# Kernel optimization log

Measured on AMD Instinct MI355X. Metric: run time of the kernel, lower is better.

Reference implementation:

```python
import jax
import jax.numpy as jnp
from jax import lax

D_MODEL = 1024
BATCH = 2
SEQ = 8192
DEPTH = 2

GRID_W = 64
CTX_LEN = 256
EPS = 1e-6
D_FF = 4 * D_MODEL
N_MOD = 6

NA_HEADS = 8
NA_HEAD_DIM = D_MODEL // 16
NA_WIDTH = NA_HEADS * NA_HEAD_DIM
NA_KH = 8
NA_KW = 16

LRU_WIDTH = D_MODEL // 2
LRU_HEADS = 8
LRU_BLOCK = LRU_WIDTH // LRU_HEADS
LRU_CONV = 4
LRU_C = 8.0

GLA_HEADS = 4
GLA_DK = D_MODEL // 16
GLA_DV = D_MODEL // 8
GLA_KEY = GLA_HEADS * GLA_DK
GLA_VAL = GLA_HEADS * GLA_DV
GLA_RANK = 16
GLA_TAU = 16.0
GLA_CHUNK = 64

GQA_HEADS = 8
GQA_KV_HEADS = 2
GQA_HEAD_DIM = D_MODEL // 16
GQA_Q = GQA_HEADS * GQA_HEAD_DIM
GQA_KV = GQA_KV_HEADS * GQA_HEAD_DIM
Q_BLOCK = 128
ROPE_THETA = 10000.0

EVEN_IN = 3 * NA_WIDTH + 2 * LRU_WIDTH
EVEN_SPLITS = (NA_WIDTH, 2 * NA_WIDTH, 3 * NA_WIDTH, 3 * NA_WIDTH + LRU_WIDTH)
ODD_IN = 2 * GLA_KEY + 2 * GLA_VAL + 2 * GLA_RANK + GQA_Q + 2 * GQA_KV
ODD_SPLITS = (GLA_KEY, 2 * GLA_KEY, 2 * GLA_KEY + GLA_VAL, 2 * GLA_KEY + 2 * GLA_VAL,
              2 * GLA_KEY + 2 * GLA_VAL + 2 * GLA_RANK,
              2 * GLA_KEY + 2 * GLA_VAL + 2 * GLA_RANK + GQA_Q,
              2 * GLA_KEY + 2 * GLA_VAL + 2 * GLA_RANK + GQA_Q + GQA_KV)


F32 = jnp.float32


def rms_norm(x, w):
    xf = x.astype(F32)
    y = xf * lax.rsqrt(jnp.mean(xf * xf, axis=-1, keepdims=True) + EPS)
    return (y * w.astype(F32)).astype(x.dtype)


def modulate(x, shift, scale):
    return x * (1.0 + scale) + shift


def _split_heads(t, n_heads):
    return t.reshape(*t.shape[:-1], n_heads, t.shape[-1] // n_heads)


def _flip(t, direction):
    return t[:, ::-1] if direction else t


def squared_relu_mlp(u, w1, w2):
    return jnp.square(jax.nn.relu(u @ w1)) @ w2


def _rope_1d(x, pos):
    f = x.shape[-1] // 2
    inv = ROPE_THETA ** (-jnp.arange(f, dtype=F32) / f)
    ang = pos.astype(F32)[:, None] * inv[None, :]
    cos = jnp.cos(ang)[None, :, None, :]
    sin = jnp.sin(ang)[None, :, None, :]
    x1 = x[..., :f].astype(F32)
    x2 = x[..., f:].astype(F32)
    return jnp.concatenate([x1 * cos - x2 * sin, x2 * cos + x1 * sin], axis=-1)


def rope_2d(x, pos_row, pos_col):
    half = x.shape[-1] // 2
    return jnp.concatenate([_rope_1d(x[..., :half], pos_row),
                            _rope_1d(x[..., half:], pos_col)], axis=-1).astype(x.dtype)


def neighbourhood_attention(q_c, k_c, v_c, q_l, k_l, v_l, rpb, need_ctx):
    bsz, s, h, dh = q_l.shape
    rows = s // GRID_W
    kh = min(NA_KH, rows)
    scale = dh ** -0.5
    kg = k_l.reshape(bsz, rows, GRID_W, h, dh)
    vg = v_l.reshape(bsz, rows, GRID_W, h, dh)
    cols = jnp.arange(GRID_W)
    col_start = jnp.clip(cols - NA_KW // 2, 0, GRID_W - NA_KW)
    col_valid = (cols[None, :] >= col_start[:, None]) & (cols[None, :] < col_start[:, None] + NA_KW)
    d_col = jnp.clip(cols[None, :] - cols[:, None], 1 - NA_KW, NA_KW - 1) + (NA_KW - 1)

    def row_block(args):
        q_row, r = args
        start = jnp.clip(r - kh // 2, 0, rows - kh)
        k_rows = lax.dynamic_slice_in_dim(kg, start, kh, axis=1)
        v_rows = lax.dynamic_slice_in_dim(vg, start, kh, axis=1)
        d_row = start + jnp.arange(kh) - r + (NA_KH - 1)
        bias = rpb[:, d_row[None, :, None], d_col[:, None, :]]
        s_loc = jnp.einsum('bwhd,bkvhd->bhwkv', q_row, k_rows).astype(F32) * scale + bias.astype(F32)
        s_loc = jnp.where(col_valid[:, None, :], s_loc, -jnp.inf)
        s_ctx = jnp.einsum('bwhd,bchd->bhwc', q_row, k_c).astype(F32) * scale
        n_loc = kh * GRID_W
        p = jax.nn.softmax(jnp.concatenate([s_loc.reshape(bsz, h, GRID_W, n_loc), s_ctx], axis=-1), axis=-1)
        p = p.astype(v_l.dtype)
        p_loc = p[..., :n_loc].reshape(bsz, h, GRID_W, kh, GRID_W)
        return (jnp.einsum('bhwkv,bkvhd->bwhd', p_loc, v_rows)
                + jnp.einsum('bhwc,bchd->bwhd', p[..., n_loc:], v_c))

    q_rows = jnp.moveaxis(q_l.reshape(bsz, rows, GRID_W, h, dh), 1, 0)
    o = lax.map(row_block, (q_rows, jnp.arange(rows)))
    o_l = jnp.moveaxis(o, 0, 1).reshape(bsz, s, h * dh)
    o_c = None
    if need_ctx:
        sc = jnp.einsum('bqhd,bkhd->bhqk', q_c, k_c).astype(F32) * scale
        pc = jax.nn.softmax(sc, axis=-1).astype(v_c.dtype)
        o_c = jnp.einsum('bhqk,bkhd->bqhd', pc, v_c).reshape(bsz, q_c.shape[1], h * dh)
    return o_c, o_l


def depthwise_conv_centred(x, w, b):
    k, ch = w.shape
    y = lax.conv_general_dilated(x, w[:, None, :].astype(x.dtype), window_strides=(1,),
                                 padding=[(k // 2, k - 1 - k // 2)],
                                 dimension_numbers=('NWC', 'WIO', 'NWC'),
                                 feature_group_count=ch)
    return y + b


def rglru_gates(x, wa, ba, wx, bx, lam):
    bsz, t, ch = x.shape
    xb = x.reshape(bsz, t, LRU_HEADS, LRU_BLOCK)
    r = jax.nn.sigmoid((jnp.einsum('bthi,hij->bthj', xb, wa).reshape(bsz, t, ch) + ba).astype(F32))
    i = jax.nn.sigmoid((jnp.einsum('bthi,hij->bthj', xb, wx).reshape(bsz, t, ch) + bx).astype(F32))
    log_a = -LRU_C * r * jax.nn.softplus(-lam.astype(F32))
    a = jnp.exp(log_a)
    b = jnp.sqrt(-jnp.expm1(2.0 * log_a)) * (i * x.astype(F32))
    return a, b


def linear_recurrence(a, b, h0):
    b = b.at[:, 0].add(a[:, 0] * h0)

    def combine(left, right):
        a_l, b_l = left
        a_r, b_r = right
        return a_l * a_r, a_r * b_l + b_r

    _, h = lax.associative_scan(combine, (a, b), axis=1)
    return h


def rglru_mixer(x_c, g_c, x_l, g_l, conv_w, conv_b, wa, ba, wx, bx, lam, need_ctx):
    xc = depthwise_conv_centred(x_c, conv_w, conv_b)
    xl = depthwise_conv_centred(x_l, conv_w, conv_b)
    bsz = x_l.shape[0]
    ys_c, ys_l = [], []
    for d in range(2):
        a_c, b_c = rglru_gates(_flip(xc, d), wa[d], ba[d], wx[d], bx[d], lam[d])
        h_c = linear_recurrence(a_c, b_c, jnp.zeros((bsz, LRU_WIDTH), F32))
        a_l, b_l = rglru_gates(_flip(xl, d), wa[d], ba[d], wx[d], bx[d], lam[d])
        h_l = linear_recurrence(a_l, b_l, h_c[:, -1])
        ys_c.append(_flip(h_c, d))
        ys_l.append(_flip(h_l, d))
    out_l = (ys_l[0] + ys_l[1]).astype(x_l.dtype) * jax.nn.gelu(g_l)
    out_c = (ys_c[0] + ys_c[1]).astype(x_c.dtype) * jax.nn.gelu(g_c) if need_ctx else None
    return out_c, out_l


def even_mixer(u_c, u_l, w_in, rpb, conv_w, conv_b, wa, ba, wx, bx, lam, w_out, need_ctx):
    qc, kc, vc, xc, gc = jnp.split(u_c @ w_in, EVEN_SPLITS, axis=-1)
    ql, kl, vl, xl, gl = jnp.split(u_l @ w_in, EVEN_SPLITS, axis=-1)
    hs = lambda t: _split_heads(t, NA_HEADS)
    na_c, na_l = neighbourhood_attention(hs(qc), hs(kc), hs(vc), hs(ql), hs(kl), hs(vl), rpb, need_ctx)
    lru_c, lru_l = rglru_mixer(xc, gc, xl, gl, conv_w, conv_b, wa, ba, wx, bx, lam, need_ctx)
    y_l = jnp.concatenate([na_l, lru_l], axis=-1) @ w_out
    y_c = jnp.concatenate([na_c, lru_c], axis=-1) @ w_out if need_ctx else None
    return y_c, y_l


def gla_chunked(q, k, v, log_a, s0):
    bsz, t, h, dk = q.shape
    dv = v.shape[-1]
    n = t // GLA_CHUNK
    rs = lambda z: z.reshape(bsz, n, GLA_CHUNK, h, z.shape[-1]).transpose(1, 0, 3, 2, 4)
    q, k, v, g = rs(q), rs(k), rs(v), rs(log_a)
    b = jnp.cumsum(g, axis=3)
    b_last = b[..., -1:, :]
    q_in = q * jnp.exp(b)
    k_in = k * jnp.exp(-b)
    mask = jnp.tril(jnp.ones((GLA_CHUNK, GLA_CHUNK), dtype=bool))
    att = jnp.where(mask, jnp.einsum('nbhtd,nbhsd->nbhts', q_in, k_in), 0.0)
    o_intra = jnp.einsum('nbhts,nbhsv->nbhtv', att, v)
    u = jnp.einsum('nbhsd,nbhsv->nbhdv', k * jnp.exp(b_last - b), v)
    decay = jnp.exp(b_last[..., 0, :])

    def step(state, inp):
        dec, u_c = inp
        return dec[..., None] * state + u_c, state

    s_final, s_prev = lax.scan(step, s0, (decay, u))
    o = o_intra + jnp.einsum('nbhtd,nbhdv->nbhtv', q_in, s_prev)
    return o.transpose(1, 0, 3, 2, 4).reshape(bsz, t, h, dv), s_final


def gla_mixer(zc, zl, wa2, ba, norm_w, need_ctx):
    def prep(z, d):
        q, k, v, _, lr = z
        qf = _split_heads(q, GLA_HEADS).astype(F32) * (GLA_DK ** -0.5)
        kf = _split_heads(k, GLA_HEADS).astype(F32)
        vf = _split_heads(v, GLA_HEADS).astype(F32)
        lr_d = lr[..., d * GLA_RANK:(d + 1) * GLA_RANK]
        log_a = jax.nn.log_sigmoid((lr_d @ wa2[d] + ba[d]).astype(F32)) / GLA_TAU
        log_a = _split_heads(log_a, GLA_HEADS)
        return _flip(qf, d), _flip(kf, d), _flip(vf, d), _flip(log_a, d)

    bsz = zl[0].shape[0]
    outs_c, outs_l = [], []
    for d in range(2):
        s0 = jnp.zeros((bsz, GLA_HEADS, GLA_DK, GLA_DV), F32)
        o_c, s_ctx = gla_chunked(*prep(zc, d), s0)
        o_l, _ = gla_chunked(*prep(zl, d), s_ctx)
        outs_c.append(_flip(o_c, d))
        outs_l.append(_flip(o_l, d))

    def finish(o, gate):
        o = rms_norm(o.astype(gate.dtype), norm_w) * jax.nn.silu(_split_heads(gate, GLA_HEADS))
        return o.reshape(*o.shape[:-2], GLA_VAL)

    y_l = finish(outs_l[0] + outs_l[1], zl[3])
    y_c = finish(outs_c[0] + outs_c[1], zc[3]) if need_ctx else None
    return y_c, y_l


def gqa_mixer(zc, zl, q_norm_w, k_norm_w, pos_row, pos_col, need_ctx):
    group = GQA_HEADS // GQA_KV_HEADS
    scale = GQA_HEAD_DIM ** -0.5

    def heads(z):
        q, k, v = z
        q = rms_norm(_split_heads(q, GQA_HEADS), q_norm_w)
        k = rms_norm(_split_heads(k, GQA_KV_HEADS), k_norm_w)
        return q, k, _split_heads(v, GQA_KV_HEADS)

    qc, kc, vc = heads(zc)
    ql, kl, vl = heads(zl)
    ql = rope_2d(ql, pos_row, pos_col)
    kl = rope_2d(kl, pos_row, pos_col)
    bsz, s = ql.shape[:2]
    k_all = jnp.concatenate([kc, kl], axis=1)
    v_all = jnp.concatenate([vc, vl], axis=1)
# ... rest of the reference not shown
```

## Files before the change

kernel.hip:

```cpp
#include <hip/hip_runtime.h>
#include <hip/hip_cooperative_groups.h>
#include <hip/hip_fp16.h>
#include <cstdio>
#include <cstdint>
namespace cg = cooperative_groups;

#ifndef MEGA
#define MEGA 1
#endif
#ifndef REPMASK
#define REPMASK 0
#endif

typedef unsigned short bf16_t;
typedef short bf16x8 __attribute__((ext_vector_type(8)));
typedef short s16x4 __attribute__((ext_vector_type(4)));
typedef float f32x4 __attribute__((ext_vector_type(4)));
typedef float f32x16 __attribute__((ext_vector_type(16)));
typedef unsigned u32x4 __attribute__((ext_vector_type(4)));
typedef unsigned u32x2 __attribute__((ext_vector_type(2)));

constexpr int DM = 1024, NB = 2, SEQ = 8192, CTX = 256, PP = SEQ + CTX, NR = NB * PP;
constexpr float EPS = 1e-6f;
constexpr float LOG2E = 1.4426950408889634f;
constexpr int HALF_LDS = 71680;
constexpr int LDS_BYTES = 2 * HALF_LDS;
#define VT ((int)(threadIdx.x & 255))
#define VB ((int)(blockIdx.x * 2 + (threadIdx.x >> 8)))
#define NVB ((int)(gridDim.x * 2))
constexpr int NPHASE = 21;

constexpr size_t WS_WFF1 = 0;
constexpr size_t WS_WFF2 = WS_WFF1 + 2ull * 4096 * 1024 * 2;
constexpr size_t WS_WINE = WS_WFF2 + 2ull * 4096 * 1024 * 2;
constexpr size_t WS_WOUTE = WS_WINE + 2560ull * 1024 * 2;
constexpr size_t WS_WINO = WS_WOUTE + 1024ull * 1024 * 2;
constexpr size_t WS_WOUTO = WS_WINO + 2560ull * 1024 * 2;
constexpr size_t WS_WLRU = WS_WOUTO + 1024ull * 1024 * 2;
constexpr size_t WS_MOD = WS_WLRU + 2048ull * 64 * 2;
constexpr size_t WS_ROPE = WS_MOD + 2ull * 3 * 6144 * 4;
constexpr size_t WS_HC = WS_ROPE + 128ull * 16 * 8;
constexpr size_t WS_U = WS_HC + 512ull * 1024 * 4;
constexpr size_t WS_REG = WS_U + (size_t)NR * 1024 * 2;
constexpr size_t R0_Q = WS_REG;
constexpr size_t R0_K = R0_Q + (size_t)NR * 512 * 2;
constexpr size_t R0_VT = R0_K + (size_t)NR * 512 * 2;
constexpr size_t R0_XL = R0_VT + (size_t)NR * 512 * 2;
constexpr size_t R0_GG = R0_XL + (size_t)NR * 512 * 2;
constexpr size_t R0_XC = R0_GG + (size_t)NR * 512 * 2;
constexpr size_t R0_AB = R0_XC + (size_t)NR * 512 * 2;
constexpr size_t R0_SUM = R0_AB + 2ull * NR * 512 * 4;
constexpr size_t R0_END = R0_SUM + 2ull * 2 * 132 * 512 * 8;
constexpr size_t R_FF = WS_REG;
constexpr size_t RFF_END = R_FF + (size_t)NR * 4096 * 2;
constexpr size_t R1_GQ = WS_REG;
constexpr size_t R1_GK = R1_GQ + (size_t)NR * 256 * 2;
constexpr size_t R1_GV = R1_GK + (size_t)NR * 256 * 2;
constexpr size_t R1_GG = R1_GV + (size_t)NR * 512 * 2;
constexpr size_t R1_LR = R1_GG + (size_t)NR * 512 * 2;
constexpr size_t R1_QG = R1_LR + (size_t)NR * 32 * 4;
constexpr size_t R1_KG = R1_QG + (size_t)NR * 512 * 2;
constexpr size_t R1_VTG = R1_KG + (size_t)NR * 128 * 2;
constexpr size_t R1_UC = R1_VTG + (size_t)NR * 128 * 2;
constexpr size_t R1_DEC = R1_UC + 16ull * 132 * 8192 * 4;
constexpr size_t R1_END = R1_DEC + 16ull * 132 * 64 * 4;
constexpr size_t WS_BAR = 268435456ull - 16384ull;
constexpr size_t WS_NEED0 = (R0_END > RFF_END ? (R0_END > R1_END ? R0_END : R1_END) : (RFF_END > R1_END ? RFF_END : R1_END));
static_assert(WS_NEED0 <= WS_BAR, "workspace overlay runs into the barrier words");
constexpr size_t WS_NEED = 268435456ull;

struct Params {
    const float *x, *c, *ctx, *c_ctx, *norm1_w, *norm2_w, *w_mod, *b_mod, *w_ff1, *w_ff2;
    const float *w_in_even, *na_rpb, *lru_conv_w, *lru_conv_b, *lru_wa, *lru_ba, *lru_wx, *lru_bx, *lru_lambda, *w_out_even;
    const float *w_in_odd, *gla_wa2, *gla_ba, *gla_norm_w, *gqa_q_norm_w, *gqa_k_norm_w, *w_out_odd, *final_norm_w;
    float* out;
    unsigned char* ws;
    int ph_lo, ph_hi;
};

__device__ __forceinline__ unsigned f2bf(float f) { unsigned u = __float_as_uint(f); u += 0x7fffu + ((u >> 16) & 1u); return u >> 16; }
typedef float f32x2_t __attribute__((ext_vector_type(2)));
typedef __bf16 bf16x2_t __attribute__((ext_vector_type(2)));
__device__ __forceinline__ unsigned pack2(float a, float b) { const f32x2_t v = {a, b}; const bf16x2_t r = __builtin_convertvector(v, bf16x2_t); return __builtin_bit_cast(unsigned, r); }
__device__ __forceinline__ float bf2f(unsigned h) { return __uint_as_float(h << 16); }
__device__ __forceinline__ float bflo(unsigned w) { return __uint_as_float(w << 16); }
__device__ __forceinline__ float bfhi(unsigned w) { return __uint_as_float(w & 0xffff0000u); }
__device__ __forceinline__ float sigmoidf_(float z) { return 1.f / (1.f + __expf(-z)); }
__device__ __forceinline__ float wave_sum(float v) {
#pragma unroll
    for (int o = 32; o > 0; o >>= 1) v += __shfl_xor(v, o);
    return v;
}
__device__ __forceinline__ int clampi(int v, int lo, int hi) { return v < lo ? lo : (v > hi ? hi : v); }

__host__ __device__ __forceinline__ int phys2log(int P) { const int t = P >> 8, q = P & 255, bj = q >> 7, wc = (q >> 5) & 3, r = q & 31; return (t << 8) + 64 * wc + 32 * bj + r; }
__device__ __forceinline__ void tr_job(float* tile, const float* __restrict__ src, int Nsrc, bf16_t* __restrict__ dst, int K, int Ndst, int mode) {
    const int tid = VT;
    const int nkt = K >> 6, ntiles = (Ndst >> 6) * nkt;
    for (int t = VB; t < ntiles; t += NVB) {
        const int n0 = (t / nkt) << 6, k0 = (t % nkt) << 6;
        __syncthreads();
        {
            const int n = tid & 63; const int nn = phys2log(n0 + n); bool valid = true; int on = nn;
            if (mode == 1) { if (nn >= 2336) valid = false; else if (nn >= 2304) on = nn - 2304 + 1536; else if (nn >= 1536) on = nn + 32; }
#pragma unroll
            for (int i = 0; i < 16; ++i) { const int k = i * 4 + (tid >> 6); tile[k * 65 + n] = valid ? src[(size_t)(k0 + k) * Nsrc + on] : 0.f; }
        }
        __syncthreads();
        {
            const int n = tid >> 2, kq = (tid & 3) * 16; unsigned w[8];
#pragma unroll
            for (int j = 0; j < 8; ++j) w[j] = pack2(tile[(kq + 2 * j) * 65 + n], tile[(kq + 2 * j + 1) * 65 + n]);
            u32x4* d = (u32x4*)(dst + (size_t)(n0 + n) * K + k0 + kq);
            d[0] = (u32x4){w[0], w[1], w[2], w[3]}; d[1] = (u32x4){w[4], w[5], w[6], w[7]};
        }
    }
}

__device__ __forceinline__ void phase_prologue(const Params& p, char* smem) {
    const int tid = VT, bid = VB, nblk = NVB;
    unsigned char* ws = p.ws;
    {
        float* sv = (float*)smem; float* red = sv + 3072; float* MOD = (float*)(ws + WS_MOD);
        for (int i = tid; i < 3072; i += 256) { const int j = i >> 10, k = i & 1023; const float v = j < 2 ? p.c[j * 1024 + k] : p.c_ctx[k]; sv[i] = v / (1.f + __expf(-v)); }
        __syncthreads();
        for (int it = bid; it < 192; it += nblk) {
            const int l = it / 96, n0 = (it % 96) * 64, col = tid & 63, kg = tid >> 6;
            const float* w = p.w_mod + (size_t)l * 1024 * 6144 + n0 + col;
            float a0 = 0.f, a1 = 0.f, a2 = 0.f;
#pragma unroll 8
            for (int k = kg * 256; k < kg * 256 + 256; ++k) { const float wv = w[(size_t)k * 6144]; a0 += sv[k] * wv; a1 += sv[1024 + k] * wv; a2 += sv[2048 + k] * wv; }
            red[(kg * 3 + 0) * 64 + col] = a0; red[(kg * 3 + 1) * 64 + col] = a1; red[(kg * 3 + 2) * 64 + col] = a2;
            __syncthreads();
            if (tid < 192) { const int j = tid >> 6, cc = tid & 63;
                const float s = red[(0 * 3 + j) * 64 + cc] + red[(1 * 3 + j) * 64 + cc] + red[(2 * 3 + j) * 64 + cc] + red[(3 * 3 + j) * 64 + cc];
                MOD[(l * 3 + j) * 6144 + n0 + cc] = s + p.b_mod[l * 6144 + n0 + cc]; }
            __syncthreads();
        }
    }
    {
        const int gt = bid * 256 + tid, gn = nblk * 256;
        float2* rope = (float2*)(ws + WS_ROPE);
        for (int i = gt; i < 2048; i += gn) { const int pos = i >> 4, f = i & 15; const float inv = powf(10000.f, -(float)f / 16.f); const float ang = (float)pos * inv; float s, c; sincosf(ang, &s, &c); rope[i] = make_float2(c, s); }
        bf16_t* wl = (bf16_t*)(ws + WS_WLRU);
        for (int i = gt; i < 2048 * 64; i += gn) { const int n = i >> 6, k = i & 63; const int h = n >> 8, d = (n >> 7) & 1, j = (n & 127) >> 1, g = n & 1;
            const float* W = g ? p.lru_wx : p.lru_wa; wl[i] = (bf16_t)f2bf(W[(((size_t)(d * 8 + h) * 64 + k) * 64) + j]); }
    }
    float* tile = (float*)smem;
    for (int l = 0; l < 2; ++l) {
        tr_job(tile, p.w_ff1 + (size_t)l * 1024 * 4096, 4096, (bf16_t*)(ws + WS_WFF1) + (size_t)l * 4096 * 1024, 1024, 4096, 0);
        tr_job(tile, p.w_ff2 + (size_t)l * 4096 * 1024, 1024, (bf16_t*)(ws + WS_WFF2) + (size_t)l * 4096 * 1024, 4096, 1024, 0);
    }
    tr_job(tile, p.w_in_even, 2560, (bf16_t*)(ws + WS_WINE), 1024, 2560, 0);
    tr_job(tile, p.w_out_even, 1024, (bf16_t*)(ws + WS_WOUTE), 1024, 1024, 0);
    tr_job(tile, p.w_in_odd, 2336, (bf16_t*)(ws + WS_WINO), 1024, 2560, 1);
    tr_job(tile, p.w_out_odd, 1024, (bf16_t*)(ws + WS_WOUTO), 1024, 1024, 0);
}

__device__ __forceinline__ void phase_ln(const float* __restrict__ srcL, const float* __restrict__ srcC, const float* __restrict__ nw, const float* __restrict__ mod, int sh_slot, int sc_slot, bool latent_only, bf16_t* __restrict__ U) {
    const int lane = VT & 63, gw = VB * 4 + (VT >> 6), nwt = NVB * 4;
    const int nrows = latent_only ? NB * SEQ : NR;
    for (int idx = gw; idx < nrows; idx += nwt) {
        int b, pi; if (latent_only) { b = idx >> 13; pi = 256 + (idx & 8191); } else { b = idx / PP; pi = idx - b * PP; }
        const int R = b * PP + pi; const bool isc = pi < 256; const int ms = isc ? 2 : b;
        const float* src = isc ? srcC + (size_t)(b * 256 + pi) * 1024 : srcL + (size_t)(b * 8192 + pi - 256) * 1024;
        f32x4 v[4]; float ss = 0.f;
#pragma unroll
        for (int i = 0; i < 4; ++i) { v[i] = *(const f32x4*)(src + i * 256 + lane * 4); ss += v[i][0] * v[i][0] + v[i][1] * v[i][1] + v[i][2] * v[i][2] + v[i][3] * v[i][3]; }
        ss = wave_sum(ss);
        const float rstd = rsqrtf(ss * (1.f / 1024.f) + EPS);
        const float* sh = mod + ms * 6144 + sh_slot * 1024; const float* sc = mod + ms * 6144 + sc_slot * 1024;
#pragma unroll
        for (int i = 0; i < 4; ++i) { const int n = i * 256 + lane * 4;
            const f32x4 w4 = *(const f32x4*)(nw + n), s4 = *(const f32x4*)(sc + n), h4 = *(const f32x4*)(sh + n);
            const f32x4 y = v[i] * rstd * w4 * (s4 + 1.f) + h4;
            *(u32x2*)(U + (size_t)R * 1024 + n) = (u32x2){pack2(y[0], y[1]), pack2(y[2], y[3])}; }
// ... 86 lines not shown
};
__device__ __forceinline__ float gelu_tanh(float x) { const float u = 0.7978845608028654f * (x + 0.044715f * x * x * x); const float t = 1.f - 2.f / (1.f + __expf(2.f * u)); return 0.5f * x * (1.f + t); }
struct EpiInEven {
    bf16_t *Qn, *Kn, *VTn, *XL, *GG;
    __device__ __forceinline__ void operator()(const f32x4 (&acc)[4][4], int Rb, int nb, int lane) const {
        const int lr = lane & 15, lq = lane >> 4;
#pragma unroll
        for (int mi = 0; mi < 4; ++mi) { const int R = Rb + mi * 16 + lr; const int b = R / PP, pi = R - b * PP;
#pragma unroll
            for (int ni = 0; ni < 4; ++ni) { const int n = nb + ni * 16 + lq * 4; const f32x4 a = acc[mi][ni];
                if (n < 512) *(u32x2*)(Qn + (size_t)R * 512 + n) = (u32x2){pack2(a[0] * (0.125f * LOG2E), a[1] * (0.125f * LOG2E)), pack2(a[2] * (0.125f * LOG2E), a[3] * (0.125f * LOG2E))};
                else if (n < 1024) *(u32x2*)(Kn + (size_t)R * 512 + (n - 512)) = (u32x2){pack2(a[0], a[1]), pack2(a[2], a[3])};
                else if (n < 1536) { const int hh = (n - 1024) >> 6, d0 = (n - 1024) & 63; bf16_t* vp = VTn + ((size_t)((b * 8 + hh) * 64 + d0)) * PP + pi;
#pragma unroll
                    for (int e = 0; e < 4; ++e) vp[(size_t)e * PP] = (bf16_t)f2bf(a[e]); }
                else if (n < 2048) *(u32x2*)(XL + (size_t)R * 512 + (n - 1536)) = (u32x2){pack2(a[0], a[1]), pack2(a[2], a[3])};
                else *(u32x2*)(GG + (size_t)R * 512 + (n - 2048)) = (u32x2){pack2(gelu_tanh(a[0]), gelu_tanh(a[1])), pack2(gelu_tanh(a[2]), gelu_tanh(a[3]))};
            } }
    }
};
struct EpiLru {
    const bf16_t* XC; __half2* AB; const float *ba, *bx, *lam;
    __device__ __forceinline__ void operator()(const f32x4 (&acc)[4][4], int Rb, int nb, int lane) const {
        const int lr = lane & 15, lq = lane >> 4;
        const int h = nb >> 8, d = (nb >> 7) & 1, colb = nb & 127;
#pragma unroll
        for (int mi = 0; mi < 4; ++mi) { const int R = Rb + mi * 16 + lr;
#pragma unroll
            for (int ni = 0; ni < 4; ++ni) { const int j0 = (colb + ni * 16 + lq * 4) >> 1; const int c = h * 64 + j0; __half2 o[2];
#pragma unroll
                for (int e2 = 0; e2 < 2; ++e2) { const int cc = c + e2;
                    const float za = acc[mi][ni][2 * e2] + ba[d * 512 + cc], zx = acc[mi][ni][2 * e2 + 1] + bx[d * 512 + cc];
                    const float r = sigmoidf_(za), ig = sigmoidf_(zx);
                    const float sp = log1pf(__expf(-lam[d * 512 + cc]));
                    const float la = -8.f * r * sp;
                    const float xv = bf2f(XC[(size_t)R * 512 + cc]);
                    const float bb = sqrtf(fmaxf(-expm1f(2.f * la), 0.f)) * ig * xv;
                    o[e2] = __floats2half2_rn(la, bb); }
                __half2* dst = AB + ((size_t)d * NR + R) * 512 + c; dst[0] = o[0]; dst[1] = o[1]; } }
    }
};
struct EpiInOdd {
    bf16_t *Gq, *Gk, *Gv, *Gg, *Qg, *Kg, *VTg; float* LR; const float *qnw, *knw; const float2* rope;
    __device__ __forceinline__ void operator()(const f32x4 (&acc)[4][4], int Rb, int nb, int lane) const {
        const int lr = lane & 15, lq = lane >> 4;
        if (nb < 1536) {
#pragma unroll
            for (int mi = 0; mi < 4; ++mi) { const int R = Rb + mi * 16 + lr;
#pragma unroll
                for (int ni = 0; ni < 4; ++ni) { const int n = nb + ni * 16 + lq * 4; const f32x4 a = acc[mi][ni];
                    if (n < 256) *(u32x2*)(Gq + (size_t)R * 256 + n) = (u32x2){pack2(a[0], a[1]), pack2(a[2], a[3])};
                    else if (n < 512) *(u32x2*)(Gk + (size_t)R * 256 + (n - 256)) = (u32x2){pack2(a[0], a[1]), pack2(a[2], a[3])};
                    else if (n < 1024) *(u32x2*)(Gv + (size_t)R * 512 + (n - 512)) = (u32x2){pack2(a[0], a[1]), pack2(a[2], a[3])};
                    else { f32x4 s;
#pragma unroll
                        for (int e = 0; e < 4; ++e) s[e] = a[e] * sigmoidf_(a[e]);
                        *(u32x2*)(Gg + (size_t)R * 512 + (n - 1024)) = (u32x2){pack2(s[0], s[1]), pack2(s[2], s[3])}; } } }
        } else if (nb < 2176) {
            const bool isq = nb < 2048; const float* nwp = isq ? qnw : knw;
#pragma unroll
            for (int mi = 0; mi < 4; ++mi) { const int R = Rb + mi * 16 + lr; const int b = R / PP, pi = R - b * PP;
                float ss = 0.f;
#pragma unroll
                for (int ni = 0; ni < 4; ++ni)
#pragma unroll
                    for (int e = 0; e < 4; ++e) ss += acc[mi][ni][e] * acc[mi][ni][e];
                ss += __shfl_xor(ss, 16); ss += __shfl_xor(ss, 32);
                const float rstd = rsqrtf(ss * (1.f / 64.f) + EPS);
                f32x4 y[4];
#pragma unroll
// ... 143 lines not shown
        float a[8];
        { const f32x4 b0 = *(const f32x4*)(p.lru_conv_b + c8), b1 = *(const f32x4*)(p.lru_conv_b + c8 + 4); a[0] = b0[0]; a[1] = b0[1]; a[2] = b0[2]; a[3] = b0[3]; a[4] = b1[0]; a[5] = b1[1]; a[6] = b1[2]; a[7] = b1[3]; }
#pragma unroll
        for (int j = 0; j < 4; ++j) { const int pj = pi + j - 2;
            if (pj >= lo && pj < hi) { const u32x4 xv = *(const u32x4*)(XL + (size_t)(b * PP + pj) * 512 + c8);
                const f32x4 w0 = *(const f32x4*)(p.lru_conv_w + j * 512 + c8), w1 = *(const f32x4*)(p.lru_conv_w + j * 512 + c8 + 4);
                a[0] += w0[0] * bflo(xv[0]); a[1] += w0[1] * bfhi(xv[0]); a[2] += w0[2] * bflo(xv[1]); a[3] += w0[3] * bfhi(xv[1]);
                a[4] += w1[0] * bflo(xv[2]); a[5] += w1[1] * bfhi(xv[2]); a[6] += w1[2] * bflo(xv[3]); a[7] += w1[3] * bfhi(xv[3]); } }
        *(u32x4*)(XC + (size_t)R * 512 + c8) = (u32x4){pack2(a[0], a[1]), pack2(a[2], a[3]), pack2(a[4], a[5]), pack2(a[6], a[7])};
    }
}

__device__ __forceinline__ void phase_scan1(const Params& p) {
    const __half2* AB = (const __half2*)(p.ws + R0_AB); float2* SUM = (float2*)(p.ws + R0_SUM);
    for (int it = VB; it < 1056; it += NVB) {
        const int cgp = it & 1, tc = (it >> 1) % 132, db = (it >> 1) / 132, b = db & 1, d = db >> 1;
        const int c = cgp * 256 + VT;
        const __half2* ab = AB + ((size_t)d * NR + (size_t)b * PP + tc * 64) * 512 + c;
        float h = 0.f, ap = 0.f;
#pragma unroll 8
        for (int s = 0; s < 64; ++s) { const int tt = d ? 63 - s : s; const __half2 v = ab[(size_t)tt * 512]; const float la = __low2float(v), bb = __high2float(v); h = __expf(la) * h + bb; ap += la; }
        SUM[((size_t)(d * 2 + b) * 132 + tc) * 512 + c] = make_float2(__expf(ap), h);
    }
}
__device__ __forceinline__ void phase_scan2(const Params& p) {
    const __half2* AB = (const __half2*)(p.ws + R0_AB); const float2* SUM = (const float2*)(p.ws + R0_SUM);
    const bf16_t* GG = (const bf16_t*)(p.ws + R0_GG); bf16_t* MO = (bf16_t*)(p.ws + WS_U);
    for (int it = VB; it < 528; it += NVB) {
        const int cgp = it & 1, tc = (it >> 1) % 132, b = (it >> 1) / 132;
        const int c = cgp * 256 + VT; const size_t R0 = (size_t)b * PP + tc * 64;
        float hf[64];
        {
            float h = 0.f; const float2* sm = SUM + ((size_t)(0 * 2 + b) * 132) * 512 + c;
            for (int jj = 0; jj < tc; ++jj) { const float2 s = sm[(size_t)jj * 512]; h = s.x * h + s.y; }
            const __half2* ab = AB + ((size_t)0 * NR + R0) * 512 + c;
#pragma unroll
            for (int s = 0; s < 64; ++s) { const __half2 v = ab[(size_t)s * 512]; h = __expf(__low2float(v)) * h + __high2float(v); hf[s] = h; }
        }
        {
            const int j = tc < 4 ? 3 - tc : 135 - tc;
            float h = 0.f; const float2* sm = SUM + ((size_t)(1 * 2 + b) * 132) * 512 + c;
            for (int jj = 0; jj < j; ++jj) { const int tcj = jj < 4 ? 3 - jj : 135 - jj; const float2 s = sm[(size_t)tcj * 512]; h = s.x * h + s.y; }
            const __half2* ab = AB + ((size_t)1 * NR + R0) * 512 + c;
#pragma unroll
            for (int s = 0; s < 64; ++s) { const int tt = 63 - s; const __half2 v = ab[(size_t)tt * 512]; h = __expf(__low2float(v)) * h + __high2float(v);
                const float g = bf2f(GG[(R0 + tt) * 512 + c]);
                MO[(R0 + tt) * 1024 + 512 + c] = (bf16_t)f2bf((hf[tt] + h) * g); }
        }
    }
}

__device__ __forceinline__ void gla_gates(const Params& p, float* gs, const float* __restrict__ LR, size_t R0, int d, int h) {
    const int tid = VT, dk = tid & 63, tg = tid >> 6;
    float wv[16];
#pragma unroll
    for (int r = 0; r < 16; ++r) wv[r] = p.gla_wa2[(d * 16 + r) * 256 + h * 64 + dk];
    const float bav = p.gla_ba[d * 256 + h * 64 + dk];
    for (int ti = 0; ti < 16; ++ti) { const int t = tg * 16 + ti; const float* lrp = LR + (R0 + t) * 32 + d * 16; float z = bav;
#pragma unroll
        for (int r = 0; r < 16; ++r) z += lrp[r] * wv[r];
        const float ls = fminf(z, 0.f) - log1pf(__expf(-fabsf(z))); gs[t * 64 + dk] = ls * (1.f / 16.f); }
    __syncthreads();
    if (tid < 64) { float s = 0.f;
        if (d == 0) { for (int t = 0; t < 64; ++t) { s += gs[t * 64 + tid]; gs[t * 64 + tid] = s; } }
        else { for (int t = 63; t >= 0; --t) { s += gs[t * 64 + tid]; gs[t * 64 + tid] = s; } } }
    __syncthreads();
}
__device__ __forceinline__ void gla_load_vt(bf16_t* VTs, const bf16_t* __restrict__ Gv, size_t R0, int h) {
    const int tid = VT, t = tid >> 2, vq = (tid & 3) * 32; const bf16_t* src = Gv + (R0 + t) * 512 + h * 128 + vq;
#pragma unroll
    for (int q = 0; q < 4; ++q) { const u32x4 v = *(const u32x4*)(src + q * 8);
#pragma unroll
        for (int e = 0; e < 4; ++e) { VTs[(vq + q * 8 + 2 * e) * 72 + t] = (bf16_t)(v[e] & 0xffffu); VTs[(vq + q * 8 + 2 * e + 1) * 72 + t] = (bf16_t)(v[e] >> 16); } }
}
__device__ __forceinline__ void phase_gla1(const Params& p, char* smem) {
    unsigned char* ws = p.ws;
    const bf16_t* Gk = (const bf16_t*)(ws + R1_GK); const bf16_t* Gv = (const bf16_t*)(ws + R1_GV); const float* LR = (const float*)(ws + R1_LR);
    float* UC = (float*)(ws + R1_UC); float* DEC = (float*)(ws + R1_DEC);
    float* gs = (float*)smem; bf16_t* KD = (bf16_t*)(smem + 16384); bf16_t* VTs = KD + 64 * 72;
    const int tid = VT, lane = tid & 63, w = tid >> 6, lr = lane & 15, lq = lane >> 4;
    for (int it = VB; it < 2112; it += NVB) {
        const int tc = it % 132, h = (it / 132) & 3, d = (it / 528) & 1, b = it / 1056;
        const size_t R0 = (size_t)b * PP + tc * 64;
        __syncthreads();
        gla_gates(p, gs, LR, R0, d, h);
        const int tl = d ? 0 : 63;
        { const int t = tid >> 2, dq = (tid & 3) * 16; const bf16_t* src = Gk + (R0 + t) * 256 + h * 64 + dq;
#pragma unroll
            for (int q = 0; q < 2; ++q) { const u32x4 v = *(const u32x4*)(src + q * 8);
#pragma unroll
                for (int e = 0; e < 4; ++e) { const int dk0 = dq + q * 8 + 2 * e;
                    const float k0 = bflo(v[e]) * __expf(gs[tl * 64 + dk0] - gs[t * 64 + dk0]); const float k1 = bfhi(v[e]) * __expf(gs[tl * 64 + dk0 + 1] - gs[t * 64 + dk0 + 1]);
                    KD[dk0 * 72 + t] = (bf16_t)f2bf(k0); KD[(dk0 + 1) * 72 + t] = (bf16_t)f2bf(k1); } } }
        gla_load_vt(VTs, Gv, R0, h);
        __syncthreads();
        f32x4 acc[8];
#pragma unroll
        for (int i = 0; i < 8; ++i) acc[i] = (f32x4){0.f, 0.f, 0.f, 0.f};
#pragma unroll
        for (int ks = 0; ks < 2; ++ks) { const bf16x8 a = *(const bf16x8*)(KD + (16 * w + lr) * 72 + ks * 32 + lq * 8);
#pragma unroll
            for (int nt = 0; nt < 8; ++nt) { const bf16x8 bb = *(const bf16x8*)(VTs + (16 * nt + lr) * 72 + ks * 32 + lq * 8); acc[nt] = __builtin_amdgcn_mfma_f32_16x16x32_bf16(a, bb, acc[nt], 0, 0, 0); } }
        const int j = d == 0 ? tc : (tc < 4 ? 3 - tc : 135 - tc);
        const size_t chain = (size_t)((b * 2 + d) * 4 + h);
        float* up = UC + (chain * 132 + j) * 8192;
#pragma unroll
        for (int nt = 0; nt < 8; ++nt)
#pragma unroll
            for (int e = 0; e < 4; ++e) up[(16 * w + 4 * lq + e) * 128 + 16 * nt + lr] = acc[nt][e];
        if (tid < 64) DEC[(chain * 132 + j) * 64 + tid] = __expf(gs[tl * 64 + tid]);
    }
}
__device__ __forceinline__ void phase_gla2(const Params& p) {
    float* UC = (float*)(p.ws + R1_UC); const float* DEC = (const float*)(p.ws + R1_DEC);
    const int gt = VB * 256 + VT, gn = NVB * 256;
    for (int e = gt; e < 16 * 8192; e += gn) { const int chain = e >> 13, el = e & 8191, dk = el >> 7;
        float* u = UC + (size_t)chain * 132 * 8192 + el; const float* dec = DEC + (size_t)chain * 132 * 64 + dk; float S = 0.f;
#pragma unroll 4
        for (int j = 0; j < 132; ++j) { const float uv = u[(size_t)j * 8192]; const float dv = dec[j * 64]; u[(size_t)j * 8192] = S; S = dv * S + uv; } }
}
__device__ __forceinline__ void phase_gla3(const Params& p, char* smem) {
    unsigned char* ws = p.ws;
    const bf16_t* Gq = (const bf16_t*)(ws + R1_GQ); const bf16_t* Gk = (const bf16_t*)(ws + R1_GK); const bf16_t* Gv = (const bf16_t*)(ws + R1_GV); const bf16_t* Gg = (const bf16_t*)(ws + R1_GG);
    const float* LR = (const float*)(ws + R1_LR); const float* UC = (const float*)(ws + R1_UC); bf16_t* MO = (bf16_t*)(ws + WS_U);
    float* gs = (float*)smem; bf16_t* ATT = (bf16_t*)smem; bf16_t* QI = (bf16_t*)(smem + 16384); bf16_t* KI = QI + 64 * 72; bf16_t* VTs = KI + 64 * 72; bf16_t* SPT = VTs + 128 * 72;
    const int tid = VT, lane = tid & 63, w = tid >> 6, lr = lane & 15, lq = lane >> 4;
    for (int it = VB; it < 1024; it += NVB) {
        const int tcl = it & 127, h = (it >> 7) & 3, b = it >> 9; const int tc = 4 + tcl;
        const size_t R0 = (size_t)b * PP + tc * 64;
        __syncthreads();
        gla_load_vt(VTs, Gv, R0, h);
        f32x4 acc[8];
#pragma unroll
        for (int i = 0; i < 8; ++i) acc[i] = (f32x4){0.f, 0.f, 0.f, 0.f};
        for (int d = 0; d < 2; ++d) {
            const int j = d == 0 ? tc : 135 - tc; const size_t chain = (size_t)((b * 2 + d) * 4 + h);
            __syncthreads();
            gla_gates(p, gs, LR, R0, d, h);
            { const int t = tid >> 2, dq = (tid & 3) * 16; const bf16_t* qs = Gq + (R0 + t) * 256 + h * 64 + dq; const bf16_t* ksrc = Gk + (R0 + t) * 256 + h * 64 + dq;
#pragma unroll
                for (int q = 0; q < 2; ++q) { const u32x4 qv = *(const u32x4*)(qs + q * 8), kv = *(const u32x4*)(ksrc + q * 8); u32x4 qo, ko;
#pragma unroll
                    for (int e = 0; e < 4; ++e) { const int dk0 = dq + q * 8 + 2 * e; const float g0 = gs[t * 64 + dk0], g1 = gs[t * 64 + dk0 + 1];
                        const float e0 = __expf(g0), e1 = __expf(g1);
                        qo[e] = pack2(bflo(qv[e]) * 0.125f * e0, bfhi(qv[e]) * 0.125f * e1); ko[e] = pack2(bflo(kv[e]) / e0, bfhi(kv[e]) / e1); }
                    *(u32x4*)(QI + t * 72 + dq + q * 8) = qo; *(u32x4*)(KI + t * 72 + dq + q * 8) = ko; } }
            { const int dk = tid >> 2, vq = (tid & 3) * 32; const float* sp = UC + (chain * 132 + j) * 8192 + dk * 128 + vq;
#pragma unroll
                for (int q = 0; q < 8; ++q) { const f32x4 v = *(const f32x4*)(sp + q * 4);
#pragma unroll
                    for (int e = 0; e < 4; ++e) SPT[(vq + q * 4 + e) * 72 + dk] = (bf16_t)f2bf(v[e]); } }
            __syncthreads();
            f32x4 at[4];
#pragma unroll
            for (int i = 0; i < 4; ++i) at[i] = (f32x4){0.f, 0.f, 0.f, 0.f};
#pragma unroll
            for (int ks = 0; ks < 2; ++ks) { const bf16x8 a = *(const bf16x8*)(QI + (16 * w + lr) * 72 + ks * 32 + lq * 8);
#pragma unroll
                for (int nt = 0; nt < 4; ++nt) { const bf16x8 bb = *(const bf16x8*)(KI + (16 * nt + lr) * 72 + ks * 32 + lq * 8); at[nt] = __builtin_amdgcn_mfma_f32_16x16x32_bf16(a, bb, at[nt], 0, 0, 0); } }
#pragma unroll
            for (int nt = 0; nt < 4; ++nt)
#pragma unroll
                for (int e = 0; e < 4; ++e) { const int t = 16 * w + 4 * lq + e, s = 16 * nt + lr; const bool keep = d == 0 ? (s <= t) : (s >= t); ATT[t * 72 + s] = (bf16_t)f2bf(keep ? at[nt][e] : 0.f); }
            __syncthreads();
#pragma unroll
            for (int ks = 0; ks < 2; ++ks) { const bf16x8 a1 = *(const bf16x8*)(ATT + (16 * w + lr) * 72 + ks * 32 + lq * 8); const bf16x8 a2 = *(const bf16x8*)(QI + (16 * w + lr) * 72 + ks * 32 + lq * 8);
#pragma unroll
                for (int nt = 0; nt < 8; ++nt) { const bf16x8 b1 = *(const bf16x8*)(VTs + (16 * nt + lr) * 72 + ks * 32 + lq * 8); const bf16x8 b2 = *(const bf16x8*)(SPT + (16 * nt + lr) * 72 + ks * 32 + lq * 8);
                    acc[nt] = __builtin_amdgcn_mfma_f32_16x16x32_bf16(a1, b1, acc[nt], 0, 0, 0); acc[nt] = __builtin_amdgcn_mfma_f32_16x16x32_bf16(a2, b2, acc[nt], 0, 0, 0); } }
        }
#pragma unroll
// ... 236 lines not shown
            for (int m = 0; m < 4; ++m)
#pragma unroll
                for (int bj = 0; bj < 2; ++bj)
#pragma unroll
                    for (int n = 0; n < 2; ++n) a2[m][bj * 2 + n] = acc[ai][bj][m][n];
            e(a2, u.pm * 256 + ai * 128 + wr * 64, u.pn * 256 + wc * 64, lane);
        }
    }
};
struct LatentOrder {
    pg8::StaticOrder S;
    __device__ void init(int N, int G, int c) { S.init(64 * 256, N, G, c); }
    __device__ bool next(int i, pg8::Unit& u) const { if (!S.next(i, u)) return false; u.pm = u.pm + 1 + (u.pm >= 32 ? 1 : 0); return true; }
    __device__ __forceinline__ void a_ready(const pg8::Unit&) const {}
    __device__ __forceinline__ void done(const pg8::Unit&) const {}
};
template <class E> __device__ __forceinline__ void gemm256(char* smem_all, const bf16_t* A, const bf16_t* WT, int N, int K, bool latent_only, const E& e) {
    PG8_LAS unsigned char* lds = (PG8_LAS unsigned char*)smem_all;
    pg8::Gemm g{A, WT, NR, N, K};
    EpiAdapt<E> ea{e};
    if (latent_only) { LatentOrder S; S.init(N, (int)gridDim.x, (int)blockIdx.x); pg8::gemm_phase<EpiAdapt<E>, LatentOrder, true, true>(lds, g, S, ea); }
    else { pg8::StaticOrder S; S.init(NR, N, (int)gridDim.x, (int)blockIdx.x); pg8::gemm_phase<EpiAdapt<E>, pg8::StaticOrder, true, true>(lds, g, S, ea); }
}

template <int ph> __device__ __forceinline__ void run_phase(const Params& p, char* smem_all) {
    char* smem = smem_all + (threadIdx.x >> 8) * HALF_LDS;
    unsigned char* ws = p.ws;
    float* MOD = (float*)(ws + WS_MOD); float* Hc = (float*)(ws + WS_HC); float* Hl = p.out; bf16_t* U = (bf16_t*)(ws + WS_U);
    if constexpr (ph == 0) { phase_prologue(p, smem); }
    if constexpr (ph == 1) { phase_ln(p.x, p.ctx, p.norm1_w, MOD, 0, 1, false, U); }
    if constexpr (ph == 2) { { EpiInEven e{(bf16_t*)(ws + R0_Q), (bf16_t*)(ws + R0_K), (bf16_t*)(ws + R0_VT), (bf16_t*)(ws + R0_XL), (bf16_t*)(ws + R0_GG)};
        gemm256(smem_all, U, (const bf16_t*)(ws + WS_WINE), 2560, 1024, false, e); } }
    if constexpr (ph == 3) { phase_na(p, smem_all); }
    if constexpr (ph == 4) { { EpiLru e{(const bf16_t*)(ws + R0_XC), (__half2*)(ws + R0_AB), p.lru_ba, p.lru_bx, p.lru_lambda};
        gemm128_phase(smem, (const bf16_t*)(ws + R0_XC), 512, (const bf16_t*)(ws + WS_WLRU), 64, 132, 16, 0, 1, e); } }
    if constexpr (ph == 5) { phase_scan1(p); }
    if constexpr (ph == 6) { phase_scan2(p); }
    if constexpr (ph == 7) { { EpiResid e{p.x, p.ctx, Hl, Hc, MOD, 2}; gemm256(smem_all, U, (const bf16_t*)(ws + WS_WOUTE), 1024, 1024, false, e); } }
    if constexpr (ph == 8) { phase_ln(Hl, Hc, p.norm2_w, MOD, 3, 4, false, U); }
    if constexpr (ph == 9) { { EpiFF1 e{(bf16_t*)(ws + R_FF)}; gemm256(smem_all, U, (const bf16_t*)(ws + WS_WFF1), 4096, 1024, false, e); } }
    if constexpr (ph == 10) { { EpiResid e{Hl, Hc, Hl, Hc, MOD, 5}; gemm256(smem_all, (const bf16_t*)(ws + R_FF), (const bf16_t*)(ws + WS_WFF2), 1024, 4096, false, e); } }
    if constexpr (ph == 11) { phase_ln(Hl, Hc, p.norm1_w + 1024, MOD + 3 * 6144, 0, 1, false, U); }
    if constexpr (ph == 12) { { EpiInOdd e{(bf16_t*)(ws + R1_GQ), (bf16_t*)(ws + R1_GK), (bf16_t*)(ws + R1_GV), (bf16_t*)(ws + R1_GG), (bf16_t*)(ws + R1_QG), (bf16_t*)(ws + R1_KG), (bf16_t*)(ws + R1_VTG),
                          (float*)(ws + R1_LR), p.gqa_q_norm_w, p.gqa_k_norm_w, (const float2*)(ws + WS_ROPE)};
        gemm256(smem_all, U, (const bf16_t*)(ws + WS_WINO), 2560, 1024, false, e); } }
    if constexpr (ph == 13) { phase_gla1(p, smem); }
    if constexpr (ph == 14) { phase_gla2(p); phase_gqa(p, smem_all); }
    if constexpr (ph == 15) { phase_gla3(p, smem); }
    if constexpr (ph == 16) { { EpiResid e{Hl, Hc, Hl, Hc, MOD + 3 * 6144, 2}; gemm256(smem_all, U, (const bf16_t*)(ws + WS_WOUTO), 1024, 1024, true, e); } }
    if constexpr (ph == 17) { phase_ln(Hl, Hc, p.norm2_w + 1024, MOD + 3 * 6144, 3, 4, true, U); }
    if constexpr (ph == 18) { { EpiFF1 e{(bf16_t*)(ws + R_FF)}; gemm256(smem_all, U, (const bf16_t*)(ws + WS_WFF1) + (size_t)4096 * 1024, 4096, 1024, true, e); } }
    if constexpr (ph == 19) { { EpiResid e{Hl, Hc, Hl, Hc, MOD + 3 * 6144, 5}; gemm256(smem_all, (const bf16_t*)(ws + R_FF), (const bf16_t*)(ws + WS_WFF2) + (size_t)4096 * 1024, 1024, 4096, true, e); } }
    if constexpr (ph == 20) { phase_final(p.final_norm_w, Hl); }
}

#if MEGA
template <int PH> __device__ __forceinline__ void run_all(const Params& p, char* smem, cg::grid_group& grid, const XcdBarrier& xb) {
    if constexpr (PH < NPHASE) {
        run_phase<PH>(p, smem);
        if constexpr ((REPMASK >> PH) & 1) { xcd_barrier(xb); run_phase<PH>(p, smem); }
        if constexpr (PH + 1 < NPHASE) { if constexpr (PH == 0) grid.sync(); else xcd_barrier(xb); }
        run_all<PH + 1>(p, smem, grid, xb);
    }
}
__global__ void __launch_bounds__(512, 2) hybrid_fwd(Params p) {
    extern __shared__ __attribute__((aligned(16))) char smem[];
    __shared__ uint4 xb_words;
    cg::grid_group grid = cg::this_grid();
    if (threadIdx.x == 0) xb_words = make_uint4(0u, 0u, 0u, 0u);
    __syncthreads();
    const XcdBarrier xb = xcd_barrier_post((unsigned*)(p.ws + WS_BAR), (volatile LAS unsigned*)&xb_words);
    run_all<0>(p, smem, grid, xb);
}
#else
template <int PH> __global__ void __launch_bounds__(512, 2) phase_k(Params p) {
    extern __shared__ __attribute__((aligned(16))) char smem[];
    run_phase<PH>(p, smem);
}
template <int PH> static bool setup_all() {
    if constexpr (PH < NPHASE) { if (hipFuncSetAttribute((const void*)phase_k<PH>, hipFuncAttributeMaxDynamicSharedMemorySize, LDS_BYTES) != hipSuccess) return false; return setup_all<PH + 1>(); }
// ... 39 lines not shown
```

Baseline: 2.143 ms.

## Precompute LRU softplus, cheapen gate math, parallelise GLA gate cumsum

Moves the per-element softplus of lru_lambda into a small table built once in the prologue, so the LRU epilogue reads it instead of recomputing it. The epilogue also swaps expm1f for a short Taylor series or a fast exp, and uses the hardware sqrt and reciprocal in the sigmoid. The GLA gate cumulative sum, previously done serially by 64 threads over 64 steps, becomes a per-thread-group running sum plus an offset from four partials kept in extra LDS; HALF_LDS grows to hold them. It also unrolls the scan prefix loops and adds an optional REPMASK hook that repeats GQA for timing. The fast-math intrinsics may change numerics slightly, and the larger LDS footprint may affect occupancy.

```diff
diff --git a/kernel.hip b/kernel.hip
--- a/kernel.hip
+++ b/kernel.hip
@@ -23,7 +23,7 @@
 constexpr int DM = 1024, NB = 2, SEQ = 8192, CTX = 256, PP = SEQ + CTX, NR = NB * PP;
 constexpr float EPS = 1e-6f;
 constexpr float LOG2E = 1.4426950408889634f;
-constexpr int HALF_LDS = 71680;
+constexpr int HALF_LDS = 72704;
 constexpr int LDS_BYTES = 2 * HALF_LDS;
 #define VT ((int)(threadIdx.x & 255))
 #define VB ((int)(blockIdx.x * 2 + (threadIdx.x >> 8)))
@@ -39,7 +39,8 @@
 constexpr size_t WS_WLRU = WS_WOUTO + 1024ull * 1024 * 2;
 constexpr size_t WS_MOD = WS_WLRU + 2048ull * 64 * 2;
 constexpr size_t WS_ROPE = WS_MOD + 2ull * 3 * 6144 * 4;
-constexpr size_t WS_HC = WS_ROPE + 128ull * 16 * 8;
+constexpr size_t WS_SP = WS_ROPE + 128ull * 16 * 8;
+constexpr size_t WS_HC = WS_SP + 2ull * 512 * 4;
 constexpr size_t WS_U = WS_HC + 512ull * 1024 * 4;
 constexpr size_t WS_REG = WS_U + (size_t)NR * 1024 * 2;
 constexpr size_t R0_Q = WS_REG;
@@ -85,7 +86,7 @@
 __device__ __forceinline__ float bf2f(unsigned h) { return __uint_as_float(h << 16); }
 __device__ __forceinline__ float bflo(unsigned w) { return __uint_as_float(w << 16); }
 __device__ __forceinline__ float bfhi(unsigned w) { return __uint_as_float(w & 0xffff0000u); }
-__device__ __forceinline__ float sigmoidf_(float z) { return 1.f / (1.f + __expf(-z)); }
+__device__ __forceinline__ float sigmoidf_(float z) { return __builtin_amdgcn_rcpf(1.f + __expf(-z)); }
 __device__ __forceinline__ float wave_sum(float v) {
 #pragma unroll
     for (int o = 32; o > 0; o >>= 1) v += __shfl_xor(v, o);
@@ -142,6 +143,8 @@
         const int gt = bid * 256 + tid, gn = nblk * 256;
         float2* rope = (float2*)(ws + WS_ROPE);
         for (int i = gt; i < 2048; i += gn) { const int pos = i >> 4, f = i & 15; const float inv = powf(10000.f, -(float)f / 16.f); const float ang = (float)pos * inv; float s, c; sincosf(ang, &s, &c); rope[i] = make_float2(c, s); }
+        float* spt = (float*)(ws + WS_SP);
+        for (int i = gt; i < 1024; i += gn) spt[i] = log1pf(__expf(-p.lru_lambda[i]));
         bf16_t* wl = (bf16_t*)(ws + WS_WLRU);
         for (int i = gt; i < 2048 * 64; i += gn) { const int n = i >> 6, k = i & 63; const int h = n >> 8, d = (n >> 7) & 1, j = (n & 127) >> 1, g = n & 1;
             const float* W = g ? p.lru_wx : p.lru_wa; wl[i] = (bf16_t)f2bf(W[(((size_t)(d * 8 + h) * 64 + k) * 64) + j]); }
@@ -294,10 +297,12 @@
                 for (int e2 = 0; e2 < 2; ++e2) { const int cc = c + e2;
                     const float za = acc[mi][ni][2 * e2] + ba[d * 512 + cc], zx = acc[mi][ni][2 * e2 + 1] + bx[d * 512 + cc];
                     const float r = sigmoidf_(za), ig = sigmoidf_(zx);
-                    const float sp = log1pf(__expf(-lam[d * 512 + cc]));
-                    const float la = -8.f * r * sp;
+                    const float la = -8.f * r * lam[d * 512 + cc];
                     const float xv = bf2f(XC[(size_t)R * 512 + cc]);
-                    const float bb = sqrtf(fmaxf(-expm1f(2.f * la), 0.f)) * ig * xv;
+                    const float x2 = 2.f * la;
+                    const float ser = -x2 * (1.f + x2 * 0.5f * (1.f + x2 * (1.f / 3.f) * (1.f + x2 * 0.25f * (1.f + x2 * 0.2f))));
+                    const float om = (x2 > -0.25f) ? ser : 1.f - __expf(x2);
+                    const float bb = __builtin_amdgcn_sqrtf(fmaxf(om, 0.f)) * ig * xv;
                     o[e2] = __floats2half2_rn(la, bb); }
                 __half2* dst = AB + ((size_t)d * NR + R) * 512 + c; dst[0] = o[0]; dst[1] = o[1]; } }
     }
@@ -507,6 +512,7 @@
         float hf[64];
         {
             float h = 0.f; const float2* sm = SUM + ((size_t)(0 * 2 + b) * 132) * 512 + c;
+#pragma unroll 8
             for (int jj = 0; jj < tc; ++jj) { const float2 s = sm[(size_t)jj * 512]; h = s.x * h + s.y; }
             const __half2* ab = AB + ((size_t)0 * NR + R0) * 512 + c;
 #pragma unroll
@@ -515,6 +521,7 @@
         {
             const int j = tc < 4 ? 3 - tc : 135 - tc;
             float h = 0.f; const float2* sm = SUM + ((size_t)(1 * 2 + b) * 132) * 512 + c;
+#pragma unroll 8
             for (int jj = 0; jj < j; ++jj) { const int tcj = jj < 4 ? 3 - jj : 135 - jj; const float2 s = sm[(size_t)tcj * 512]; h = s.x * h + s.y; }
             const __half2* ab = AB + ((size_t)1 * NR + R0) * 512 + c;
 #pragma unroll
@@ -525,20 +532,24 @@
     }
 }
 
-__device__ __forceinline__ void gla_gates(const Params& p, float* gs, const float* __restrict__ LR, size_t R0, int d, int h) {
+__device__ __forceinline__ void gla_gates(const Params& p, float* gs, float* part, const float* __restrict__ LR, size_t R0, int d, int h) {
     const int tid = VT, dk = tid & 63, tg = tid >> 6;
     float wv[16];
 #pragma unroll
     for (int r = 0; r < 16; ++r) wv[r] = p.gla_wa2[(d * 16 + r) * 256 + h * 64 + dk];
     const float bav = p.gla_ba[d * 256 + h * 64 + dk];
-    for (int ti = 0; ti < 16; ++ti) { const int t = tg * 16 + ti; const float* lrp = LR + (R0 + t) * 32 + d * 16; float z = bav;
+    float run = 0.f;
+    for (int ti = 0; ti < 16; ++ti) { const int t = tg * 16 + (d ? 15 - ti : ti); const float* lrp = LR + (R0 + t) * 32 + d * 16; float z = bav;
 #pragma unroll
         for (int r = 0; r < 16; ++r) z += lrp[r] * wv[r];
-        const float ls = fminf(z, 0.f) - log1pf(__expf(-fabsf(z))); gs[t * 64 + dk] = ls * (1.f / 16.f); }
+        const float ls = fminf(z, 0.f) - __logf(1.f + __expf(-fabsf(z))); run += ls * (1.f / 16.f); gs[t * 64 + dk] = run; }
+    part[tg * 64 + dk] = run;
     __syncthreads();
-    if (tid < 64) { float s = 0.f;
-        if (d == 0) { for (int t = 0; t < 64; ++t) { s += gs[t * 64 + tid]; gs[t * 64 + tid] = s; } }
-        else { for (int t = 63; t >= 0; --t) { s += gs[t * 64 + tid]; gs[t * 64 + tid] = s; } } }
+    float off = 0.f;
+#pragma unroll
+    for (int g = 0; g < 4; ++g) { const float pv = part[g * 64 + dk]; off += (d == 0 ? (g < tg) : (g > tg)) ? pv : 0.f; }
+#pragma unroll
+    for (int ti = 0; ti < 16; ++ti) gs[(tg * 16 + ti) * 64 + dk] += off;
     __syncthreads();
 }
 __device__ __forceinline__ void gla_load_vt(bf16_t* VTs, const bf16_t* __restrict__ Gv, size_t R0, int h) {
@@ -552,13 +563,13 @@
     unsigned char* ws = p.ws;
     const bf16_t* Gk = (const bf16_t*)(ws + R1_GK); const bf16_t* Gv = (const bf16_t*)(ws + R1_GV); const float* LR = (const float*)(ws + R1_LR);
     float* UC = (float*)(ws + R1_UC); float* DEC = (float*)(ws + R1_DEC);
-    float* gs = (float*)smem; bf16_t* KD = (bf16_t*)(smem + 16384); bf16_t* VTs = KD + 64 * 72;
+    float* gs = (float*)smem; bf16_t* KD = (bf16_t*)(smem + 16384); bf16_t* VTs = KD + 64 * 72; float* part = (float*)(smem + 71680);
     const int tid = VT, lane = tid & 63, w = tid >> 6, lr = lane & 15, lq = lane >> 4;
     for (int it = VB; it < 2112; it += NVB) {
         const int tc = it % 132, h = (it / 132) & 3, d = (it / 528) & 1, b = it / 1056;
         const size_t R0 = (size_t)b * PP + tc * 64;
         __syncthreads();
-        gla_gates(p, gs, LR, R0, d, h);
+        gla_gates(p, gs, part, LR, R0, d, h);
         const int tl = d ? 0 : 63;
         { const int t = tid >> 2, dq = (tid & 3) * 16; const bf16_t* src = Gk + (R0 + t) * 256 + h * 64 + dq;
 #pragma unroll
@@ -598,7 +609,7 @@
     unsigned char* ws = p.ws;
     const bf16_t* Gq = (const bf16_t*)(ws + R1_GQ); const bf16_t* Gk = (const bf16_t*)(ws + R1_GK); const bf16_t* Gv = (const bf16_t*)(ws + R1_GV); const bf16_t* Gg = (const bf16_t*)(ws + R1_GG);
     const float* LR = (const float*)(ws + R1_LR); const float* UC = (const float*)(ws + R1_UC); bf16_t* MO = (bf16_t*)(ws + WS_U);
-    float* gs = (float*)smem; bf16_t* ATT = (bf16_t*)smem; bf16_t* QI = (bf16_t*)(smem + 16384); bf16_t* KI = QI + 64 * 72; bf16_t* VTs = KI + 64 * 72; bf16_t* SPT = VTs + 128 * 72;
+    float* gs = (float*)smem; bf16_t* ATT = (bf16_t*)smem; bf16_t* QI = (bf16_t*)(smem + 16384); bf16_t* KI = QI + 64 * 72; bf16_t* VTs = KI + 64 * 72; bf16_t* SPT = VTs + 128 * 72; float* part = (float*)(smem + 71680);
     const int tid = VT, lane = tid & 63, w = tid >> 6, lr = lane & 15, lq = lane >> 4;
     for (int it = VB; it < 1024; it += NVB) {
         const int tcl = it & 127, h = (it >> 7) & 3, b = it >> 9; const int tc = 4 + tcl;
@@ -611,7 +622,7 @@
         for (int d = 0; d < 2; ++d) {
             const int j = d == 0 ? tc : 135 - tc; const size_t chain = (size_t)((b * 2 + d) * 4 + h);
             __syncthreads();
-            gla_gates(p, gs, LR, R0, d, h);
+            gla_gates(p, gs, part, LR, R0, d, h);
             { const int t = tid >> 2, dq = (tid & 3) * 16; const bf16_t* qs = Gq + (R0 + t) * 256 + h * 64 + dq; const bf16_t* ksrc = Gk + (R0 + t) * 256 + h * 64 + dq;
 #pragma unroll
                 for (int q = 0; q < 2; ++q) { const u32x4 qv = *(const u32x4*)(qs + q * 8), kv = *(const u32x4*)(ksrc + q * 8); u32x4 qo, ko;
@@ -914,7 +925,7 @@
     if constexpr (ph == 2) { { EpiInEven e{(bf16_t*)(ws + R0_Q), (bf16_t*)(ws + R0_K), (bf16_t*)(ws + R0_VT), (bf16_t*)(ws + R0_XL), (bf16_t*)(ws + R0_GG)};
         gemm256(smem_all, U, (const bf16_t*)(ws + WS_WINE), 2560, 1024, false, e); } }
     if constexpr (ph == 3) { phase_na(p, smem_all); }
-    if constexpr (ph == 4) { { EpiLru e{(const bf16_t*)(ws + R0_XC), (__half2*)(ws + R0_AB), p.lru_ba, p.lru_bx, p.lru_lambda};
+    if constexpr (ph == 4) { { EpiLru e{(const bf16_t*)(ws + R0_XC), (__half2*)(ws + R0_AB), p.lru_ba, p.lru_bx, (const float*)(ws + WS_SP)};
         gemm128_phase(smem, (const bf16_t*)(ws + R0_XC), 512, (const bf16_t*)(ws + WS_WLRU), 64, 132, 16, 0, 1, e); } }
     if constexpr (ph == 5) { phase_scan1(p); }
     if constexpr (ph == 6) { phase_scan2(p); }
@@ -927,7 +938,7 @@
                           (float*)(ws + R1_LR), p.gqa_q_norm_w, p.gqa_k_norm_w, (const float2*)(ws + WS_ROPE)};
         gemm256(smem_all, U, (const bf16_t*)(ws + WS_WINO), 2560, 1024, false, e); } }
     if constexpr (ph == 13) { phase_gla1(p, smem); }
-    if constexpr (ph == 14) { phase_gla2(p); phase_gqa(p, smem_all); }
+    if constexpr (ph == 14) { phase_gla2(p); phase_gqa(p, smem_all); if constexpr ((REPMASK >> 21) & 1) phase_gqa(p, smem_all); }
     if constexpr (ph == 15) { phase_gla3(p, smem); }
     if constexpr (ph == 16) { { EpiResid e{Hl, Hc, Hl, Hc, MOD + 3 * 6144, 2}; gemm256(smem_all, U, (const bf16_t*)(ws + WS_WOUTO), 1024, 1024, true, e); } }
     if constexpr (ph == 17) { phase_ln(Hl, Hc, p.norm2_w + 1024, MOD + 3 * 6144, 3, 4, true, U); }
```

Measured after the change: 1.987 ms. 7.3% less time.
